# Kernel optimization log

Measured on AMD Instinct MI355X. Metric: run time of the kernel, lower is better.

The kernel has to match this reference:

```python
"""One inference step of a hybrid diffusion / flow-matching backbone (DEPTH layers, shared weights).

Every layer: adaLN-modulated sandwich-normed parallel-head-group token mixer
(MLA attention | chunked spatial-gating MLP | short gated conv, one combined input
projection, one output projection) followed by an adaLN-modulated sandwich-normed
squared-ReLU MLP.

Inputs:
  x_prompt    (BATCH, SEQ, D_MODEL)                  context tokens of new requests
  x_sample    (DEC_BATCH, DEC_SEQ, D_MODEL)          noisy latent tokens (grid, GRID_W columns)
  cache_ckv   (DEC_BATCH, DEPTH, PAST_LEN, KV_LORA)  cached normalised MLA latent of context
  cache_krope (DEC_BATCH, DEPTH, PAST_LEN, QK_ROPE)  cached (unrotated) decoupled rope key of context
  c           (DEC_BATCH, D_MODEL)                   conditioning vector of latent requests
  c_ctx       (D_MODEL,)                             learned constant conditioning of context tokens
  + per-layer weights stacked along a leading DEPTH axis.
Output tuple:
  (y_prompt  (BATCH, SEQ, D_MODEL),
   y_sample  (DEC_BATCH, DEC_SEQ, D_MODEL),
   new_ckv   (BATCH, DEPTH, SEQ, KV_LORA),
   new_krope (BATCH, DEPTH, SEQ, QK_ROPE))
"""
import math
import jax, jax.numpy as jnp
from jax import lax

D_MODEL = 1024
BATCH = 32
SEQ = 256
DEPTH = 4
DEC_BATCH = 4
DEC_SEQ = 1024
PAST_LEN = 512

GRID_W = 64
N_HEADS_A = 4
QK_NOPE = 128
QK_ROPE = 64
V_HEAD = 128
Q_LORA = 384
KV_LORA = 256
WIDTH_A = N_HEADS_A * V_HEAD
ROPE_THETA = 10000.0
WIDTH_B = 256
N_HEADS_B = 4
HEAD_B = WIDTH_B // N_HEADS_B
CHUNK = 128
WIDTH_C = 256
CONV_W = 3
D_FF = 4 * D_MODEL
MIX_WIDTH = WIDTH_A + WIDTH_B + WIDTH_C
IN_SPLITS = (Q_LORA, KV_LORA, QK_ROPE, WIDTH_B, WIDTH_B, WIDTH_C, WIDTH_C, WIDTH_C)
IN_COLS = Q_LORA + KV_LORA + QK_ROPE + 2 * WIDTH_B + 3 * WIDTH_C
N_MOD = 6
EPS = 1e-6


def rmsnorm(x, g):
    xf = x.astype(jnp.float32)
    y = xf * lax.rsqrt(jnp.mean(xf * xf, axis=-1, keepdims=True) + EPS)
    return (y * g.astype(jnp.float32)).astype(x.dtype)


def axial_rope_tables(n_tokens):
    """cos/sin of shape (N, 2, QK_ROPE//4): axis 0 = grid row, axis 1 = grid column."""
    rows = n_tokens // GRID_W
    row = jnp.repeat(jnp.arange(rows, dtype=jnp.float32), GRID_W)
    col = jnp.tile(jnp.arange(GRID_W, dtype=jnp.float32), rows)
    nf = QK_ROPE // 4
    inv = ROPE_THETA ** (-jnp.arange(nf, dtype=jnp.float32) / nf)
    ang = jnp.stack([row[:, None] * inv, col[:, None] * inv], axis=1)
    return jnp.cos(ang), jnp.sin(ang)


def apply_axial_rope(x, cos, sin):
    """x (..., N, QK_ROPE); first half of dims rotated by row, second half by column."""
    xs = x.astype(jnp.float32).reshape(x.shape[:-1] + (2, 2, QK_ROPE // 4))
    x1, x2 = xs[..., 0, :], xs[..., 1, :]
    out = jnp.stack([x1 * cos - x2 * sin, x1 * sin + x2 * cos], axis=-2)
    return out.reshape(x.shape).astype(x.dtype)


def split_projection(z):
    idx, acc = [], 0
    for s in IN_SPLITS[:-1]:
        acc += s
        idx.append(acc)
    return jnp.split(z, idx, axis=-1)


def modulation(cond, w_ada, b_ada):
    """cond (B, D) -> six (B, 1, D) tensors: shift/scale/gate for mixer and for MLP."""
    m = jax.nn.silu(cond) @ w_ada + b_ada
    return jnp.split(m[:, None, :], N_MOD, axis=-1)


def mla_queries(q_c, g_q, w_uq):
    q = jnp.einsum('bnr,rhd->bhnd', rmsnorm(q_c, g_q), w_uq)
    return q[..., :QK_NOPE], q[..., QK_NOPE:]


def mla_keys_values(ckv, w_ukv):
    kv = jnp.einsum('blr,rhd->bhld', ckv, w_ukv)
    return kv[..., :QK_NOPE], kv[..., QK_NOPE:]


def mla_attend(q_nope, q_rope, k_nope, k_rope, v):
    b, _, n, _ = q_nope.shape
    scale = 1.0 / math.sqrt(QK_NOPE + QK_ROPE)
    s = (jnp.einsum('bhnd,bhld->bhnl', q_nope, k_nope)
         + jnp.einsum('bhnd,bld->bhnl', q_rope, k_rope)) * scale
    p = jax.nn.softmax(s.astype(jnp.float32), axis=-1).astype(v.dtype)
    o = jnp.einsum('bhnl,bhld->bnhd', p, v)
    return o.reshape(b, n, WIDTH_A)


def chunk_gmlp(u, v, g_v, w_s, b_s):
    """u * (W_s v + b) with W_s (N_HEADS_B, CHUNK, CHUNK) mixing positions inside each 128-chunk."""
    b, n, _ = v.shape
    vn = rmsnorm(v, g_v).reshape(b, n // CHUNK, CHUNK, N_HEADS_B, HEAD_B)
    mixed = jnp.einsum('hpq,bcqhd->bcphd', w_s, vn) + b_s.T[None, None, :, :, None]
    return u * mixed.reshape(b, n, WIDTH_B)


def short_conv(bg, cg, hh, w_conv):
    """B * centred depthwise width-3 conv(C * h)."""
    n = hh.shape[1]
    z = cg * hh
    pad = CONV_W // 2
    zp = jnp.pad(z, ((0, 0), (pad, pad), (0, 0)))
    y = zp[:, 0:n] * w_conv[0]
    for k in range(1, CONV_W):
        y = y + zp[:, k:k + n] * w_conv[k]
    return bg * y


def trunk_layer(x, cond, ctx_ckv, ctx_krope, rope,
                w_ada, b_ada, g_pre_mix, w_in, g_q, w_uq, g_kv, w_ukv,
                g_v, w_s, b_s, w_conv, w_out, g_post_mix,
                g_pre_ffn, w_ff1, w_ff2, g_post_ffn):
    """Context mode when ctx_ckv is None (no position, attend to self only);
    latent mode otherwise (axial rope, one softmax over cached context keys + latent keys)."""
    sh1, sc1, ga1, sh2, sc2, ga2 = modulation(cond, w_ada, b_ada)
    h = rmsnorm(x, g_pre_mix) * (1.0 + sc1) + sh1
    q_c, ckv_raw, kr, u, v, bg, cg, hh = split_projection(h @ w_in)
    u = jax.nn.gelu(u)
    v = jax.nn.gelu(v)
    ckv = rmsnorm(ckv_raw, g_kv)
    q_nope, q_rope = mla_queries(q_c, g_q, w_uq)
    k_nope, v_a = mla_keys_values(ckv, w_ukv)
    if ctx_ckv is None:
        o_a = mla_attend(q_nope, q_rope, k_nope, kr, v_a)
    else:
        cos, sin = rope
        q_rope = apply_axial_rope(q_rope, cos, sin)
        kr_lat = apply_axial_rope(kr, cos, sin)
        kc_nope, vc = mla_keys_values(ctx_ckv, w_ukv)
        o_a = mla_attend(q_nope, q_rope,
                         jnp.concatenate([kc_nope, k_nope], axis=2),
                         jnp.concatenate([ctx_krope, kr_lat], axis=1),
                         jnp.concatenate([vc, v_a], axis=2))
    o_b = chunk_gmlp(u, v, g_v, w_s, b_s)
    o_c = short_conv(bg, cg, hh, w_conv)
    mix = jnp.concatenate([o_a, o_b, o_c], axis=-1) @ w_out
    x = x + ga1 * rmsnorm(mix, g_post_mix)
    h2 = rmsnorm(x, g_pre_ffn) * (1.0 + sc2) + sh2
    f = jnp.square(jax.nn.relu(h2 @ w_ff1)) @ w_ff2
    x = x + ga2 * rmsnorm(f, g_post_ffn)
    return x, ckv, kr


def setup_inputs(seed: int = 0) -> dict:
    key = jax.random.key(seed)
    ks = jax.random.split(key, 24)
    f32 = jnp.float32

    def nrm(k, shape, scale):
        return jax.random.normal(k, shape, f32) * scale

    def gain(k, shape):
        return 1.0 + 0.02 * jax.random.normal(k, shape, f32)

    return {
        "x_prompt": nrm(ks[0], (BATCH, SEQ, D_MODEL), 1.0),
        "x_sample": nrm(ks[1], (DEC_BATCH, DEC_SEQ, D_MODEL), 1.0),
        "cache_ckv": nrm(ks[2], (DEC_BATCH, DEPTH, PAST_LEN, KV_LORA), 1.0),
        "cache_krope": nrm(ks[3], (DEC_BATCH, DEPTH, PAST_LEN, QK_ROPE), 1.0),
        "c": nrm(ks[4], (DEC_BATCH, D_MODEL), 1.0),
        "c_ctx": nrm(ks[5], (D_MODEL,), 1.0),
        "w_ada": nrm(ks[6], (DEPTH, D_MODEL, N_MOD * D_MODEL), 0.5 * D_MODEL ** -0.5),
        "b_ada": nrm(ks[7], (DEPTH, N_MOD * D_MODEL), 0.02),
        "g_pre_mix": gain(ks[8], (DEPTH, D_MODEL)),
        "w_in": nrm(ks[9], (DEPTH, D_MODEL, IN_COLS), D_MODEL ** -0.5),
        "g_q": gain(ks[10], (DEPTH, Q_LORA)),
        "w_uq": nrm(ks[11], (DEPTH, Q_LORA, N_HEADS_A, QK_NOPE + QK_ROPE), Q_LORA ** -0.5),
        "g_kv": gain(ks[12], (DEPTH, KV_LORA)),
        "w_ukv": nrm(ks[13], (DEPTH, KV_LORA, N_HEADS_A, QK_NOPE + V_HEAD), KV_LORA ** -0.5),
        "g_v": gain(ks[14], (DEPTH, WIDTH_B)),
        "w_s": nrm(ks[15], (DEPTH, N_HEADS_B, CHUNK, CHUNK), CHUNK ** -0.5),
        "b_s": 1.0 + nrm(ks[16], (DEPTH, N_HEADS_B, CHUNK), 0.02),
        "w_conv": nrm(ks[17], (DEPTH, CONV_W, WIDTH_C), CONV_W ** -0.5),
        "w_out": nrm(ks[18], (DEPTH, MIX_WIDTH, D_MODEL), MIX_WIDTH ** -0.5),
        "g_post_mix": gain(ks[19], (DEPTH, D_MODEL)),
        "g_pre_ffn": gain(ks[20], (DEPTH, D_MODEL)),
        "w_ff1": nrm(ks[21], (DEPTH, D_MODEL, D_FF), D_MODEL ** -0.5),
        "w_ff2": nrm(ks[22], (DEPTH, D_FF, D_MODEL), D_FF ** -0.5),
        "g_post_ffn": gain(ks[23], (DEPTH, D_MODEL)),
    }


def reference(x_prompt, x_sample, cache_ckv, cache_krope, c, c_ctx,
              w_ada, b_ada, g_pre_mix, w_in, g_q, w_uq, g_kv, w_ukv,
              g_v, w_s, b_s, w_conv, w_out, g_post_mix,
              g_pre_ffn, w_ff1, w_ff2, g_post_ffn):
    rope = axial_rope_tables(x_sample.shape[1])
    cond_ctx = c_ctx[None, :]
    xp, xs = x_prompt, x_sample
    ckv_list, kr_list = [], []
    for l in range(DEPTH):
        layer_w = (w_ada[l], b_ada[l], g_pre_mix[l], w_in[l], g_q[l], w_uq[l], g_kv[l], w_ukv[l],
                   g_v[l], w_s[l], b_s[l], w_conv[l], w_out[l], g_post_mix[l],
                   g_pre_ffn[l], w_ff1[l], w_ff2[l], g_post_ffn[l])
        xp, ckv_l, kr_l = trunk_layer(xp, cond_ctx, None, None, None, *layer_w)
        ckv_list.append(ckv_l)
        kr_list.append(kr_l)
        xs, _, _ = trunk_layer(xs, c, cache_ckv[:, l], cache_krope[:, l], rope, *layer_w)
    new_ckv = jnp.stack(ckv_list, axis=1)
    new_krope = jnp.stack(kr_list, axis=1)
    return (xp, xs, new_ckv, new_krope)
```

## Files before the change

### kernel.hip

```cpp
#include <hip/hip_runtime.h>
#include <hip/hip_cooperative_groups.h>
#include <cstdio>
namespace cg = cooperative_groups;

#ifndef MK_PER_PHASE
#define MK_PER_PHASE 0
#endif

#ifndef PROBE_DUP
#define PROBE_DUP -1
#endif
#define LAS __attribute__((address_space(3)))
typedef unsigned short bf16;
typedef short bf16x8 __attribute__((ext_vector_type(8)));
typedef float f32x2 __attribute__((ext_vector_type(2)));
typedef float f32x4 __attribute__((ext_vector_type(4)));
typedef float f32x16 __attribute__((ext_vector_type(16)));
typedef unsigned u32x2 __attribute__((ext_vector_type(2)));
typedef unsigned u32x4 __attribute__((ext_vector_type(4)));

constexpr int DM = 1024, NTOK_P = 8192, NTOK_S = 4096, NTOK = 12288, NROWKV = 14336;
constexpr int DEPTH = 4, INC = 1984, DFF = 4096;
constexpr int ZQ = 0, ZCKV = 384, ZKR = 640, ZU = 704, ZV = 960, ZBG = 1216, ZCG = 1472, ZHH = 1728;
constexpr float EPS = 1e-6f;
// ... 305 lines not shown
        *(u32x4*)(WT + (size_t)(n0 + n) * K + k0 + 8 * c) = o; }
    asm volatile("s_waitcnt lgkmcnt(0)" ::: "memory");
}

__device__ __forceinline__ void phase_prologue(const Args& A, LAS unsigned char* lds, int wave) {
    const int lane = fresh_lane(), tid = wave * 64 + lane;
    unsigned char* ws = A.ws;
    const int bid = blockIdx.x, G = gridDim.x;
    { const int gt = bid * 512 + tid;
      if (gt < 32768) { const int n = gt >> 5, a = (gt >> 4) & 1, f = gt & 15; const int pos = a == 0 ? (n >> 6) : (n & 63);
          double inv = 1.0; for (int i = 0; i < f; ++i) inv *= 0.5623413251903491;
          double rev = (double)pos * inv * 0.15915494309189535; rev -= floor(rev);
          const float rf = (float)rev;
          ((float*)(ws + WS_ROPE))[gt] = __builtin_amdgcn_cosf(rf); ((float*)(ws + WS_ROPE))[32768 + gt] = __builtin_amdgcn_sinf(rf); } }
    for (int it = bid; it < 192; it += G) {
        const int l = it / 48, cgp = it % 48;
        LAS float* sl = (LAS float*)lds;
        for (int i = tid; i < 5120; i += 512) { const int ci = i >> 10, k = i & 1023; const float v = ci == 0 ? A.c_ctx[k] : A.c[(ci - 1) * 1024 + k]; sl[i] = v / (1.0f + __expf(-v)); }
        __syncthreads();
        float a0[5], a1[5];
#pragma unroll
        for (int ci = 0; ci < 5; ++ci) { a0[ci] = 0.f; a1[ci] = 0.f; }
        const float* wp = A.w_ada + ((size_t)l * 1024 + wave * 128) * 6144 + cgp * 128 + 2 * lane;
#pragma unroll 8
        for (int kk = 0; kk < 128; ++kk) { const f32x2 wv = *(const f32x2*)(wp + (size_t)kk * 6144); const int k = wave * 128 + kk;
#pragma unroll
            for (int ci = 0; ci < 5; ++ci) { const float s = sl[ci * 1024 + k]; a0[ci] += s * wv.x; a1[ci] += s * wv.y; } }
        LAS float* part = (LAS float*)(lds + 32768);
#pragma unroll
        for (int ci = 0; ci < 5; ++ci) { part[(wave * 5 + ci) * 128 + 2 * lane] = a0[ci]; part[(wave * 5 + ci) * 128 + 2 * lane + 1] = a1[ci]; }
        __syncthreads();
        for (int i = tid; i < 640; i += 512) { const int ci = i >> 7, col = i & 127; float s = 0.f;
#pragma unroll
            for (int w = 0; w < 8; ++w) s += part[(w * 5 + ci) * 128 + col];
            const int gcol = cgp * 128 + col; ((float*)(ws + WS_MOD))[(l * 5 + ci) * 6144 + gcol] = s + A.b_ada[l * 6144 + gcol]; }
        __syncthreads();
    }
    LAS float* scr = (LAS float*)(lds + wave * 16384);
    const int gw = bid * 8 + wave, NGW = G * 8;
    constexpr int I_IN = 16 * 62, I_UQ = 6 * 24, I_UKV = 4 * 32, I_OUT = 16 * 32, I_F1 = 16 * 128, I_F2 = 64 * 32, I_L = I_IN + I_UQ + I_UKV + I_OUT + I_F1 + I_F2;
    for (int it = gw; it < 4 * I_L; it += NGW) {
        const int l = it / I_L; int r = it % I_L;
        if (r < I_IN) { p0_transpose_item(A.w_in + (size_t)l * 1024 * INC, 1024, INC, (bf16*)(ws + WS_WIN) + (size_t)l * 2048 * 1024, scr, r, lane); continue; } r -= I_IN;
        if (r < I_UQ) { p0_transpose_item(A.w_uq + (size_t)l * 384 * 768, 384, 768, (bf16*)(ws + WS_WUQ) + (size_t)l * 768 * 384, scr, r, lane); continue; } r -= I_UQ;
        if (r < I_UKV) { p0_transpose_item(A.w_ukv + (size_t)l * 256 * 1024, 256, 1024, (bf16*)(ws + WS_WUKV) + (size_t)l * 1024 * 256, scr, r, lane); continue; } r -= I_UKV;
        if (r < I_OUT) { p0_transpose_item(A.w_out + (size_t)l * 1024 * 1024, 1024, 1024, (bf16*)(ws + WS_WOUT) + (size_t)l * 1024 * 1024, scr, r, lane); continue; } r -= I_OUT;
        if (r < I_F1) { p0_transpose_item(A.w_ff1 + (size_t)l * 1024 * 4096, 1024, 4096, (bf16*)(ws + WS_WFF1) + (size_t)l * 4096 * 1024, scr, r, lane); continue; } r -= I_F1;
        p0_transpose_item(A.w_ff2 + (size_t)l * 4096 * 1024, 4096, 1024, (bf16*)(ws + WS_WFF2) + (size_t)l * 1024 * 4096, scr, r, lane);
    }
}

__device__ __forceinline__ int cond_of_row(int r) { return r < NTOK_P ? 0 : 1 + ((r - NTOK_P) >> 10); }

__device__ __forceinline__ void norm_mod_store(const f32x4 (&v)[4], const float* g, const float* sc, const float* sh, bf16* hrow, int lane) {
    float ss = 0.f;
#pragma unroll
    for (int j = 0; j < 4; ++j) ss += sumsq4(v[j]);
    const float rstd = 1.0f / sqrtf(wave_sum(ss, lane) * (1.0f / 1024.0f) + EPS);
#pragma unroll
    for (int j = 0; j < 4; ++j) { const int idx = 4 * lane + 256 * j;
        const f32x4 gg = *(const f32x4*)(g + idx), s1 = *(const f32x4*)(sc + idx), s0 = *(const f32x4*)(sh + idx);
        const f32x4 o = v[j] * rstd * gg * (1.0f + s1) + s0;
        *(u32x2*)(hrow + idx) = pk4(o); }
}
__device__ __forceinline__ const float* x_in_row(const Args& A, int r) { return r < NTOK_P ? A.x_prompt + (size_t)r * 1024 : A.x_sample + (size_t)(r - NTOK_P) * 1024; }

__device__ __forceinline__ void phase_pre(const Args& A, int lane, int wave) {
    const int gw = blockIdx.x * 8 + wave, NGW = gridDim.x * 8;
    const float* mod = (const float*)(A.ws + WS_MOD); bf16* H = (bf16*)(A.ws + WS_H);
    for (int r0 = gw; r0 < NTOK; r0 += 2 * NGW) {
        f32x4 v[2][4];
#pragma unroll
        for (int u = 0; u < 2; ++u) { const float* xr = x_in_row(A, r0 + u * NGW);
#pragma unroll
            for (int j = 0; j < 4; ++j) v[u][j] = *(const f32x4*)(xr + 4 * lane + 256 * j); }
#pragma unroll
        for (int u = 0; u < 2; ++u) { const int r = r0 + u * NGW; const float* mb = mod + (size_t)(0 * 5 + cond_of_row(r)) * 6144;
            norm_mod_store(v[u], A.g_pre_mix, mb + 1024, mb, H + (size_t)r * 1024, lane); }
    }
}

__device__ __forceinline__ void phase_post(const Args& A, int l, int which, int lane, int wave) {
    const int gw = blockIdx.x * 8 + wave, NGW = gridDim.x * 8;
    const float* mod = (const float*)(A.ws + WS_MOD); bf16* H = (bf16*)(A.ws + WS_H); const bf16* MIX = (const bf16*)(A.ws + WS_MIX);
    const float* gp = (which == 0 ? A.g_post_mix : A.g_post_ffn) + l * 1024;
    const bool first = (l == 0 && which == 0);
    for (int r0 = gw; r0 < NTOK; r0 += 2 * NGW) {
        f32x4 v[2][4], t[2][4];
#pragma unroll
        for (int u = 0; u < 2; ++u) { const int r = r0 + u * NGW;
            const float* xr = first ? x_in_row(A, r) : A.out + (size_t)r * 1024; const bf16* tr = MIX + (size_t)r * 1024;
#pragma unroll
            for (int j = 0; j < 4; ++j) { v[u][j] = *(const f32x4*)(xr + 4 * lane + 256 * j); t[u][j] = ld4bf(tr + 4 * lane + 256 * j); } }
#pragma unroll
        for (int u = 0; u < 2; ++u) { const int r = r0 + u * NGW;
            const float* ga = mod + (size_t)(l * 5 + cond_of_row(r)) * 6144 + (which == 0 ? 2048 : 5120);
            float ss = 0.f;
#pragma unroll
            for (int j = 0; j < 4; ++j) ss += sumsq4(t[u][j]);
            const float rstd = 1.0f / sqrtf(wave_sum(ss, lane) * (1.0f / 1024.0f) + EPS);
#pragma unroll
            for (int j = 0; j < 4; ++j) { const int idx = 4 * lane + 256 * j;
                const f32x4 gg = *(const f32x4*)(gp + idx), gv = *(const f32x4*)(ga + idx);
                v[u][j] = v[u][j] + gv * (t[u][j] * rstd * gg); } }
#pragma unroll
        for (int u = 0; u < 2; ++u) { const int r = r0 + u * NGW;
#pragma unroll
            for (int j = 0; j < 4; ++j) *(f32x4*)(A.out + (size_t)r * 1024 + 4 * lane + 256 * j) = v[u][j]; }
#pragma unroll
        for (int u = 0; u < 2; ++u) { const int r = r0 + u * NGW; const int ci = cond_of_row(r);
            const float* mb = mod + (size_t)(l * 5 + ci) * 6144;
            if (which == 0) norm_mod_store(v[u], A.g_pre_ffn + l * 1024, mb + 4096, mb + 3072, H + (size_t)r * 1024, lane);
            else if (l < DEPTH - 1) { const float* mb2 = mod + (size_t)((l + 1) * 5 + ci) * 6144; norm_mod_store(v[u], A.g_pre_mix + (l + 1) * 1024, mb2 + 1024, mb2, H + (size_t)r * 1024, lane); } }
    }
}

__device__ __forceinline__ void phase_split(const Args& A, int l, int lane, int wave) {
    const int gw = blockIdx.x * 8 + wave, NGW = gridDim.x * 8;
    unsigned char* ws = A.ws;
    const bf16* Z = (const bf16*)(ws + WS_Z);
    bf16* QN = (bf16*)(ws + WS_QN); bf16* CKVN = (bf16*)(ws + WS_CKVN); bf16* KRB = (bf16*)(ws + WS_KRB); bf16* UG = (bf16*)(ws + WS_UG); bf16* VN = (bf16*)(ws + WS_VN);
    bf16* CC = (bf16*)(ws + WS_CONCAT);
    const float* ropec = (const float*)(ws + WS_ROPE); const float* ropes = ropec + 32768;
    float* out_ckv = A.out + (size_t)NTOK * 1024; float* out_kr = out_ckv + (size_t)32 * 4 * 256 * 256;
    for (int idx = gw; idx < 2048; idx += NGW) { const int r = NTOK + idx, b = idx >> 9, j = idx & 511;
        const f32x4 cv = *(const f32x4*)(A.cache_ckv + ((size_t)(b * 4 + l) * 512 + j) * 256 + 4 * lane);
        const float kv = A.cache_krope[((size_t)(b * 4 + l) * 512 + j) * 64 + lane];
        *(u32x2*)(CKVN + (size_t)r * 256 + 4 * lane) = pk4(cv);
        KRB[(size_t)r * 64 + lane] = (bf16)(cvt_pk_bf16(kv, 0.f) & 0xffffu); }
    const f32x4 gkv = *(const f32x4*)(A.g_kv + l * 256 + 4 * lane), gvv = *(const f32x4*)(A.g_v + l * 256 + 4 * lane);
    const float* wcp = A.w_conv + (size_t)l * 3 * 256 + 4 * lane;
    const f32x4 wc0 = *(const f32x4*)(wcp), wc1 = *(const f32x4*)(wcp + 256), wc2 = *(const f32x4*)(wcp + 512);
    f32x2 gq[3];
#pragma unroll
    for (int j = 0; j < 3; ++j) gq[j] = *(const f32x2*)(A.g_q + l * 384 + 2 * lane + 128 * j);
    for (int r0 = gw; r0 < NTOK; r0 += 2 * NGW) {
        f32x2 q[2][3]; f32x4 cv[2], uu[2], vv[2], bg[2], zc[2], zm[2], zp[2]; float kr[2], cs[2], sn[2];
#pragma unroll
        for (int u = 0; u < 2; ++u) { const int r = r0 + u * NGW; const bf16* z = Z + (size_t)r * INC;
            const bool prompt = r < NTOK_P; const int n = prompt ? (r & 255) : ((r - NTOK_P) & 1023), len = prompt ? 256 : 1024;
#pragma unroll
            for (int j = 0; j < 3; ++j) q[u][j] = ld2bf(z + ZQ + 2 * lane + 128 * j);
            cv[u] = ld4bf(z + ZCKV + 4 * lane); kr[u] = ld1bf(z + ZKR + lane);
            uu[u] = ld4bf(z + ZU + 4 * lane); vv[u] = ld4bf(z + ZV + 4 * lane); bg[u] = ld4bf(z + ZBG + 4 * lane);
            zc[u] = ld4bf(z + ZCG + 4 * lane) * ld4bf(z + ZHH + 4 * lane);
            zm[u] = (f32x4){0.f, 0.f, 0.f, 0.f}; zp[u] = zm[u];
            if (n > 0) zm[u] = ld4bf(z - INC + ZCG + 4 * lane) * ld4bf(z - INC + ZHH + 4 * lane);
            if (n < len - 1) zp[u] = ld4bf(z + INC + ZCG + 4 * lane) * ld4bf(z + INC + ZHH + 4 * lane);
            cs[u] = 1.f; sn[u] = 0.f;
            if (!prompt) { const int a = lane >> 5, f = lane & 15; cs[u] = ropec[n * 32 + a * 16 + f]; sn[u] = ropes[n * 32 + a * 16 + f]; } }
#pragma unroll
        for (int u = 0; u < 2; ++u) { const int r = r0 + u * NGW; const bool prompt = r < NTOK_P; const int n = prompt ? (r & 255) : ((r - NTOK_P) & 1023);
            { float ss = 0.f;
#pragma unroll
              for (int j = 0; j < 3; ++j) ss += q[u][j].x * q[u][j].x + q[u][j].y * q[u][j].y;
              const float rstd = 1.0f / sqrtf(wave_sum(ss, lane) * (1.0f / 384.0f) + EPS);
#pragma unroll
              for (int j = 0; j < 3; ++j) *(unsigned*)(QN + (size_t)r * 384 + 2 * lane + 128 * j) = cvt_pk_bf16(q[u][j].x * rstd * gq[j].x, q[u][j].y * rstd * gq[j].y); }
            { const float rstd = 1.0f / sqrtf(wave_sum(sumsq4(cv[u]), lane) * (1.0f / 256.0f) + EPS);
              const f32x4 c2 = cv[u] * rstd * gkv;
              if (prompt) *(f32x4*)(out_ckv + ((size_t)((r >> 8) * 4 + l) * 256 + n) * 256 + 4 * lane) = c2;
              *(u32x2*)(CKVN + (size_t)r * 256 + 4 * lane) = pk4(c2); }
            { float k2 = kr[u];
              if (prompt) out_kr[((size_t)((r >> 8) * 4 + l) * 256 + n) * 64 + lane] = k2;
              else { const float partner = shx(k2, 16, lane); const int p = (lane >> 4) & 1;
                  k2 = p == 0 ? k2 * cs[u] - partner * sn[u] : partner * sn[u] + k2 * cs[u]; }
              KRB[(size_t)r * 64 + lane] = (bf16)(cvt_pk_bf16(k2, 0.f) & 0xffffu); }
            *(u32x2*)(UG + (size_t)r * 256 + 4 * lane) = pk4(gelu4(uu[u]));
            { f32x4 v = gelu4(vv[u]);
              const float rstd = 1.0f / sqrtf(wave_sum(sumsq4(v), lane) * (1.0f / 256.0f) + EPS);
              *(u32x2*)(VN + (size_t)r * 256 + 4 * lane) = pk4(v * rstd * gvv); }
            { const f32x4 y = zm[u] * wc0 + zc[u] * wc1 + zp[u] * wc2;
              *(u32x2*)(CC + (size_t)r * 1024 + 768 + 4 * lane) = pk4(bg[u] * y); }
        }
    }
}

#define MFMA32(a, b, c) __builtin_amdgcn_mfma_f32_32x32x16_bf16((a), (b), (c), 0, 0, 0)
constexpr int AT_KROW = 400, AT_VROW = 144, AT_KBYTES = 64 * AT_KROW, AT_STAGE = AT_KBYTES + 128 * AT_VROW;
__device__ __forceinline__ void attn_store_tile(const f32x16& ot, float inv, bf16* crow  , int t, int hh) {
#pragma unroll
    for (int g = 0; g < 4; ++g) { u32x2 w; w.x = cvt_pk_bf16(ot[4 * g] * inv, ot[4 * g + 1] * inv); w.y = cvt_pk_bf16(ot[4 * g + 2] * inv, ot[4 * g + 3] * inv);
        *(u32x2*)(crow + 32 * t + 8 * g + 4 * hh) = w; }
}

__device__ __forceinline__ void phase_mixer(const Args& A, int l, LAS unsigned char* lds, int lane_in, int wave) {
    unsigned char* ws = A.ws;
    const bf16* Q = (const bf16*)(ws + WS_Q); const bf16* KN = (const bf16*)(ws + WS_KNOPE); const bf16* KRB = (const bf16*)(ws + WS_KRB);
    const bf16* VTP = (const bf16*)(ws + WS_VTP); const bf16* VTS = (const bf16*)(ws + WS_VTS);
    const bf16* UG = (const bf16*)(ws + WS_UG); const bf16* VN = (const bf16*)(ws + WS_VN);
    bf16* CC = (bf16*)(ws + WS_CONCAT);
    for (int rnd = 0; rnd < 2; ++rnd) {
        int it;
        if (rnd == 0) it = blockIdx.x; else { if (blockIdx.x < 128 || blockIdx.x >= 160) break; it = 256 + (int)blockIdx.x - 128; }
        if (it >= 288) break;
        int lane = lane_in; asm volatile("" : "+v"(lane));
        const int rho = lane & 31, hh = lane >> 5, tid = wave * 64 + lane;
        if (it < 192) {
            int h, q0, keys, nkeys, split, rowA, rowB; const bf16* vt;
            if (it < 64) { const int b = it >> 4, qt = it & 3; h = (it >> 2) & 3;
                q0 = NTOK_P + b * 1024 + qt * 256 + wave * 32; keys = 1536; nkeys = 1536; split = 512; rowA = NTOK + b * 512; rowB = NTOK_P + b * 1024;
                vt = VTS + (size_t)((b * 4 + h) * 128) * 1536; }
            else { const int i2 = it - 64, b = i2 >> 2; h = i2 & 3; q0 = b * 256 + wave * 32; keys = 256; nkeys = 256; split = 0; rowA = 0; rowB = b * 256;
                vt = VTP + (size_t)((b * 4 + h) * 128) * 256; }
            bf16x8 qf[12];
            { const bf16* qp = Q + (size_t)(q0 + rho) * 768 + h * 192 + 8 * hh;
#pragma unroll
              for (int ks = 0; ks < 12; ++ks) qf[ks] = *(const bf16x8*)(qp + 16 * ks); }
            f32x16 o[4];
#pragma unroll
            for (int t = 0; t < 4; ++t)
#pragma unroll
                for (int i = 0; i < 16; ++i) o[t][i] = 0.f;
            float m = -1e30f, lsum = 0.f;
            int kslot[2], kcol[2], vd[2], vc[2];
#pragma unroll
            for (int j = 0; j < 2; ++j) { const int c = tid + 512 * j, kap = c >> 4; kcol[j] = c & 15;
                kslot[j] = (kap & 32) + (kap & 3) + 4 * ((kap >> 4) & 1) + 8 * ((kap >> 2) & 3);
                vd[j] = c >> 3; vc[j] = c & 7; }
            const int rkap = tid >> 3, rc8 = tid & 7, rslot = (rkap & 32) + (rkap & 3) + 4 * ((rkap >> 4) & 1) + 8 * ((rkap >> 2) & 3);
            u32x4 sk[2], sr, sv[2];
#define AT_GLOAD(k0) do { const int rb_ = (k0) < split ? rowA + (k0) : rowB + ((k0) - split); \
                _Pragma("unroll") for (int j = 0; j < 2; ++j) sk[j] = *(const u32x4*)(KN + (size_t)(rb_ + ((tid + 512 * j) >> 4)) * 512 + h * 128 + kcol[j] * 8); \
                sr = *(const u32x4*)(KRB + (size_t)(rb_ + rkap) * 64 + rc8 * 8); \
                _Pragma("unroll") for (int j = 0; j < 2; ++j) sv[j] = *(const u32x4*)(vt + (size_t)vd[j] * keys + (k0) + vc[j] * 8); } while (0)
#define AT_SWRITE(buf) do { LAS unsigned char* sb_ = lds + (buf) * AT_STAGE; \
                _Pragma("unroll") for (int j = 0; j < 2; ++j) *(LAS u32x4*)(sb_ + kslot[j] * AT_KROW + kcol[j] * 16) = sk[j]; \
                *(LAS u32x4*)(sb_ + rslot * AT_KROW + 256 + rc8 * 16) = sr; \
                _Pragma("unroll") for (int j = 0; j < 2; ++j) *(LAS u32x4*)(sb_ + AT_KBYTES + vd[j] * AT_VROW + vc[j] * 16) = sv[j]; } while (0)
            AT_GLOAD(0); AT_SWRITE(0);
            __syncthreads();
            const int ntile = nkeys >> 6;
            for (int tI = 0; tI < ntile; ++tI) {
                if (tI + 1 < ntile) AT_GLOAD((tI + 1) * 64);
                const LAS unsigned char* sb = lds + (tI & 1) * AT_STAGE;
#pragma unroll
                for (int blk = 0; blk < 2; ++blk) {
                    const LAS unsigned char* kp = sb + (32 * blk + rho) * AT_KROW + hh * 16;
                    f32x16 sc;
#pragma unroll
                    for (int i = 0; i < 16; ++i) sc[i] = 0.f;
#pragma unroll
                    for (int ks = 0; ks < 12; ++ks) sc = MFMA32(*(const LAS bf16x8*)(kp + ks * 32), qf[ks], sc);
                    float mx = sc[0];
#pragma unroll
                    for (int i = 1; i < 16; ++i) mx = fmaxf(mx, sc[i]);
                    mx = fmaxf(mx, shx(mx, 32, lane));
                    const float mn = fmaxf(m, mx), alpha = __builtin_amdgcn_exp2f(m - mn);
                    float ps = 0.f;
#pragma unroll
                    for (int i = 0; i < 16; ++i) { sc[i] = __builtin_amdgcn_exp2f(sc[i] - mn); ps += sc[i]; }
                    lsum = lsum * alpha + ps; m = mn;
#pragma unroll
                    for (int t = 0; t < 4; ++t) o[t] = o[t] * alpha;
                    bf16x8 pb[2];
#pragma unroll
                    for (int s2 = 0; s2 < 2; ++s2) { u32x4 w; w.x = cvt_pk_bf16(sc[8 * s2 + 0], sc[8 * s2 + 1]); w.y = cvt_pk_bf16(sc[8 * s2 + 2], sc[8 * s2 + 3]); w.z = cvt_pk_bf16(sc[8 * s2 + 4], sc[8 * s2 + 5]); w.w = cvt_pk_bf16(sc[8 * s2 + 6], sc[8 * s2 + 7]);
                        pb[s2] = __builtin_bit_cast(bf16x8, w); }
                    const LAS unsigned char* vp = sb + AT_KBYTES + rho * AT_VROW + (32 * blk + 16 * hh) * 2;
#pragma unroll
                    for (int t = 0; t < 4; ++t)
#pragma unroll
                        for (int s2 = 0; s2 < 2; ++s2) o[t] = MFMA32(*(const LAS bf16x8*)(vp + 32 * t * AT_VROW + 16 * s2), pb[s2], o[t]);
                }
                if (tI + 1 < ntile) AT_SWRITE((tI + 1) & 1);
                __syncthreads();
            }
#undef AT_GLOAD
#undef AT_SWRITE
            lsum += shx(lsum, 32, lane);
            const float inv = 1.0f / lsum; bf16* crow = CC + (size_t)(q0 + rho) * 1024 + h * 128;
#pragma unroll
            for (int t = 0; t < 4; ++t) attn_store_tile(o[t], inv, crow, t, hh);
        } else {
            const int c = it - 192;
            LAS bf16* vnT = (LAS bf16*)lds;
#pragma unroll
            for (int pass = 0; pass < 8; ++pass) { const int id = tid + 512 * pass, qq = id >> 5, c8 = (id & 31) * 8;
                const bf16x8 v = *(const bf16x8*)(VN + (size_t)(c * 128 + qq) * 256 + c8);
#pragma unroll
                for (int j = 0; j < 8; ++j) vnT[(c8 + j) * 136 + qq] = (bf16)v[j]; }
            __syncthreads();
            const int hd = wave & 3, ph = wave >> 2;
#pragma unroll
            for (int pp = 0; pp < 2; ++pp) { const int pt = 2 * ph + pp;
                f32x16 acc[2];
#pragma unroll
                for (int d = 0; d < 2; ++d)
#pragma unroll
                    for (int i = 0; i < 16; ++i) acc[d][i] = 0.f;
                const float* wrow = A.w_s + ((size_t)(l * 4 + hd) * 128 + 32 * pt + rho) * 128 + 8 * hh;
                f32x4 wv[16];
#pragma unroll
                for (int ks = 0; ks < 8; ++ks) { wv[2 * ks] = *(const f32x4*)(wrow + 16 * ks); wv[2 * ks + 1] = *(const f32x4*)(wrow + 16 * ks + 4); }
#pragma unroll
                for (int ks = 0; ks < 8; ++ks) { const f32x4 w0 = wv[2 * ks], w1 = wv[2 * ks + 1];
                    u32x4 w; w.x = cvt_pk_bf16(w0.x, w0.y); w.y = cvt_pk_bf16(w0.z, w0.w); w.z = cvt_pk_bf16(w1.x, w1.y); w.w = cvt_pk_bf16(w1.z, w1.w);
                    const bf16x8 af = __builtin_bit_cast(bf16x8, w);
#pragma unroll
                    for (int d = 0; d < 2; ++d) { const bf16x8 bfr = *(const LAS bf16x8*)(vnT + (hd * 64 + 32 * d + rho) * 136 + 16 * ks + 8 * hh); acc[d] = MFMA32(af, bfr, acc[d]); } }
                float bs[16]; bf16 ugv[2][16];
#pragma unroll
                for (int i = 0; i < 16; ++i) { const int p = 32 * pt + (i & 3) + 8 * (i >> 2) + 4 * hh; bs[i] = A.b_s[(l * 4 + hd) * 128 + p];
#pragma unroll
                    for (int d = 0; d < 2; ++d) ugv[d][i] = UG[((size_t)c * 128 + p) * 256 + hd * 64 + 32 * d + rho]; }
#pragma unroll
                for (int d = 0; d < 2; ++d) { const int col = hd * 64 + 32 * d + rho;
#pragma unroll
                    for (int i = 0; i < 16; ++i) { const int p = 32 * pt + (i & 3) + 8 * (i >> 2) + 4 * hh; const size_t row = (size_t)c * 128 + p;
                        const float mixed = acc[d][i] + bs[i];
                        const float ug = __uint_as_float((unsigned)ugv[d][i] << 16);
                        CC[row * 1024 + 512 + col] = (bf16)(cvt_pk_bf16(ug * mixed, 0.f) & 0xffffu); } }
            }
            __syncthreads();
        }
    }
}

__global__ void __launch_bounds__(512, 2) fwd_megakernel(Args A) {
    extern __shared__ __attribute__((aligned(16))) unsigned char smem[];
    LAS unsigned char* lds = (LAS unsigned char*)smem;
    const int wave0 = __builtin_amdgcn_readfirstlane((int)threadIdx.x >> 6);
    unsigned* const bar = (unsigned*)(A.ws + WS_BAR);
    volatile LAS unsigned* const barst = (volatile LAS unsigned*)(lds + LDS_BARST);
    const unsigned xcc = xb_xcc_id();
    if (wave0 == 0) { const int l0 = fresh_lane(); if (l0 < 2) barst[l0] = 0u; if (l0 == 0 && A.ph_hi - A.ph_lo > 1) (void)xb_add(&bar[XB_XCNT(xcc)], 1u); }
    __syncthreads();
    if (A.ph_lo < 0) cg::this_grid().sync();
    bool dup_done = false; (void)dup_done;
    for (int ph = A.ph_lo; ph < A.ph_hi; ++ph) {
        const int wave = wave0;
#define LANE fresh_lane()
#define TID (wave * 64 + fresh_lane())
        unsigned char* ws = A.ws; asm volatile("" : "+s"(ws));
        if (ph == 0) phase_prologue(A, lds, wave);
        else if (ph == 1) phase_pre(A, LANE, wave);
        else {
            const int l = (ph - 2) / 9, k = (ph - 2) % 9;
            const int G = gridDim.x, bid = blockIdx.x;
            if (k == 0) {
                pg8::Gemm g{(const bf16*)(ws + WS_H), (const bf16*)(ws + WS_WIN) + (size_t)l * 2048 * 1024, NTOK, 2048, 1024}; pg8::StaticOrder S; S.init(NTOK, 2048, G, bid);
                EpiB16<0> E{(bf16*)(ws + WS_Z), INC, INC}; pg8::gemm_phase<EpiB16<0>, pg8::StaticOrder>(lds, g, S, E, TID);
            } else if (k == 1) phase_split(A, l, LANE, wave);
            else if (k == 2) {
                { pg8::Gemm g{(const bf16*)(ws + WS_QN), (const bf16*)(ws + WS_WUQ) + (size_t)l * 768 * 384, NTOK, 768, 384}; pg8::StaticOrder S; S.init(NTOK, 768, G, bid);
                  EpiQ E{(bf16*)(ws + WS_Q), (const float*)(ws + WS_ROPE), (const float*)(ws + WS_ROPE) + 32768}; pg8::gemm_phase<EpiQ, pg8::StaticOrder>(lds, g, S, E, TID); }
                                { pg8::Gemm g{(const bf16*)(ws + WS_CKVN), (const bf16*)(ws + WS_WUKV) + (size_t)l * 1024 * 256, NROWKV, 1024, 256}; pg8::StaticOrder S; S.init(NROWKV, 1024, G, (bid + G - 144 % G) % G);
                  EpiKV E{(bf16*)(ws + WS_KNOPE), (bf16*)(ws + WS_VTP), (bf16*)(ws + WS_VTS)}; pg8::gemm_phase<EpiKV, pg8::StaticOrder>(lds, g, S, E, TID); }
            } else if (k == 3) phase_mixer(A, l, lds, LANE, wave);
            else if (k == 4 || k == 7) {
                const bool o = (k == 4);
                pg8::Gemm g{(const bf16*)(ws + (o ? WS_CONCAT : WS_ACT)), o ? (const bf16*)(ws + WS_WOUT) + (size_t)l * 1024 * 1024 : (const bf16*)(ws + WS_WFF2) + (size_t)l * 1024 * 4096, NTOK, 1024, o ? 1024 : 4096};
                pg8::StaticOrder S; S.init(NTOK, 1024, G, bid);
                EpiB16<0> E{(bf16*)(ws + WS_MIX), 1024, 1024}; pg8::gemm_phase<EpiB16<0>, pg8::StaticOrder>(lds, g, S, E, TID);
            } else if (k == 5) phase_post(A, l, 0, LANE, wave);
            else if (k == 6) {
                pg8::Gemm g{(const bf16*)(ws + WS_H), (const bf16*)(ws + WS_WFF1) + (size_t)l * 4096 * 1024, NTOK, 4096, 1024}; pg8::StaticOrder S; S.init(NTOK, 4096, G, bid);
                EpiB16<1> E{(bf16*)(ws + WS_ACT), 4096, 4096}; pg8::gemm_phase<EpiB16<1>, pg8::StaticOrder>(lds, g, S, E, TID);
            } else phase_post(A, l, 1, LANE, wave);
        }
        if (ph + 1 < A.ph_hi) xcd_barrier(bar, xcc, barst, wave == 0 && fresh_lane() == 0);
#if PROBE_DUP >= 0
        {
            bool again = false;
            if (PROBE_DUP == 100) { if (ph + 1 < A.ph_hi) xcd_barrier(bar, xcc, barst, wave == 0 && fresh_lane() == 0); }
            else if (!dup_done) {
                const int kk = ph >= 2 ? (ph - 2) % 9 : -1;
                if (PROBE_DUP == 50) again = (ph == 0);
                else if (PROBE_DUP == 60) again = (kk == 0 || kk == 2 || kk == 4 || kk == 6 || kk == 7);
                else again = (kk == PROBE_DUP);
            }
            if (again) { dup_done = true; --ph; } else dup_done = false;
        }
#endif
    }
}

constexpr int N_PHASES = 2 + 9 * DEPTH;

extern "C" void kernel_launch(void* const* d_in, const int* in_sizes, int n_in, void* d_out, int out_size, void* d_ws, size_t ws_size, hipStream_t stream) {
    static int grid = 0;
    if (grid == 0) {
        if (n_in != 24 || ws_size < WS_END || in_sizes[9] != DEPTH * 1024 * INC) { fprintf(stderr, "kernel_launch: unexpected problem (n_in %d, ws %zu, w_in %d)\n", n_in, ws_size, n_in > 9 ? in_sizes[9] : -1); grid = -1; return; }
        int dev = 0, cus = 0, per_cu = 0;
        hipGetDevice(&dev); hipDeviceGetAttribute(&cus, hipDeviceAttributeMultiprocessorCount, dev);
        if (hipFuncSetAttribute((const void*)fwd_megakernel, hipFuncAttributeMaxDynamicSharedMemorySize, LDS_BYTES) != hipSuccess) { fprintf(stderr, "kernel_launch: hipFuncSetAttribute failed\n"); grid = -1; return; }
        if (hipOccupancyMaxActiveBlocksPerMultiprocessor(&per_cu, (const void*)fwd_megakernel, 512, LDS_BYTES) != hipSuccess || per_cu < 1) { fprintf(stderr, "kernel_launch: occupancy query says %d\n", per_cu); per_cu = 1; }
        (void)hipGetLastError();
        grid = cus * 1;
        fprintf(stderr, "kernel_launch: grid %d (cus %d, per_cu %d)\n", grid, cus, per_cu);
    }
    if (grid < 0) return;
    if (hipMemsetAsync((char*)d_ws + WS_BAR, 0, 16384, stream) != hipSuccess) { fprintf(stderr, "kernel_launch: memset failed\n"); return; }
    Args a{};
    const float** ap = (const float**)&a;
    for (int i = 0; i < 24; ++i) ap[i] = (const float*)d_in[i];
    a.out = (float*)d_out; a.ws = (unsigned char*)d_ws;
#if MK_PER_PHASE
    for (int ph = 0; ph < N_PHASES; ++ph) { a.ph_lo = ph; a.ph_hi = ph + 1; hipLaunchKernelGGL(fwd_megakernel, dim3(grid), dim3(512), LDS_BYTES, stream, a); }
#else
    a.ph_lo = 0; a.ph_hi = N_PHASES;
    void* args[] = {&a};
    hipError_t e = hipLaunchCooperativeKernel((const void*)fwd_megakernel, dim3(grid), dim3(512), args, LDS_BYTES, stream);
    if (e != hipSuccess) fprintf(stderr, "kernel_launch: cooperative launch failed: %s (grid %d)\n", hipGetErrorString(e), grid);
#endif
}
```

Baseline: 2.120 ms.

## Split heavy attention keys across wave halves, stage norm vectors in LDS

The heavy sample-attention work items are re-partitioned so each block handles 128 query rows with the two wave halves splitting the key blocks. Their partial softmax states are merged through LDS, which raises the item count so more blocks are busy. The attention key loop is manually double-buffered with inline-asm global loads and explicit vmcnt waits, and the score MFMA chain is split into two accumulators. The pre/post norm phases now preload gain and modulation vectors into LDS per block, and the post phase fuses its store loops. This adds extra barriers, an LDS merge step and fragile asm-based waitcnt handling.

```diff
diff --git a/kernel.hip b/kernel.hip
--- a/kernel.hip
+++ b/kernel.hip
@@ -381,22 +381,29 @@
 
 __device__ __forceinline__ int cond_of_row(int r) { return r < NTOK_P ? 0 : 1 + ((r - NTOK_P) >> 10); }
 
-__device__ __forceinline__ void norm_mod_store(const f32x4 (&v)[4], const float* g, const float* sc, const float* sh, bf16* hrow, int lane) {
+__device__ __forceinline__ void norm_mod_store(const f32x4 (&v)[4], const LAS float* g, const LAS float* sc, const LAS float* sh, bf16* hrow, int lane) {
     float ss = 0.f;
 #pragma unroll
     for (int j = 0; j < 4; ++j) ss += sumsq4(v[j]);
     const float rstd = 1.0f / sqrtf(wave_sum(ss, lane) * (1.0f / 1024.0f) + EPS);
 #pragma unroll
     for (int j = 0; j < 4; ++j) { const int idx = 4 * lane + 256 * j;
-        const f32x4 gg = *(const f32x4*)(g + idx), s1 = *(const f32x4*)(sc + idx), s0 = *(const f32x4*)(sh + idx);
+        const f32x4 gg = *(const LAS f32x4*)(g + idx), s1 = *(const LAS f32x4*)(sc + idx), s0 = *(const LAS f32x4*)(sh + idx);
         const f32x4 o = v[j] * rstd * gg * (1.0f + s1) + s0;
         *(u32x2*)(hrow + idx) = pk4(o); }
 }
 __device__ __forceinline__ const float* x_in_row(const Args& A, int r) { return r < NTOK_P ? A.x_prompt + (size_t)r * 1024 : A.x_sample + (size_t)(r - NTOK_P) * 1024; }
-
-__device__ __forceinline__ void phase_pre(const Args& A, int lane, int wave) {
+__device__ __forceinline__ void fill_vec(LAS float* dst, const float* src, int tid) { if (tid < 256) *(LAS f32x4*)(dst + 4 * tid) = *(const f32x4*)(src + 4 * tid); }
+
+__device__ __forceinline__ void phase_pre(const Args& A, LAS unsigned char* lds, int lane, int wave) {
     const int gw = blockIdx.x * 8 + wave, NGW = gridDim.x * 8;
     const float* mod = (const float*)(A.ws + WS_MOD); bf16* H = (bf16*)(A.ws + WS_H);
+    LAS float* P = (LAS float*)lds;
+    { const int t2 = (wave & 3) * 64 + lane, hv = wave >> 2;
+      for (int v = hv; v < 11; v += 2) { const float* src = v == 0 ? A.g_pre_mix : (v <= 5 ? mod + (size_t)(v - 1) * 6144 + 1024 : mod + (size_t)(v - 6) * 6144);
+          const int slot = v == 0 ? 1 : (v <= 5 ? 7 + (v - 1) : 12 + (v - 6));
+          *(LAS f32x4*)(P + slot * 1024 + 4 * t2) = *(const f32x4*)(src + 4 * t2); } }
+    __syncthreads();
     for (int r0 = gw; r0 < NTOK; r0 += 2 * NGW) {
         f32x4 v[2][4];
 #pragma unroll
@@ -404,16 +411,27 @@
 #pragma unroll
             for (int j = 0; j < 4; ++j) v[u][j] = *(const f32x4*)(xr + 4 * lane + 256 * j); }
 #pragma unroll
-        for (int u = 0; u < 2; ++u) { const int r = r0 + u * NGW; const float* mb = mod + (size_t)(0 * 5 + cond_of_row(r)) * 6144;
-            norm_mod_store(v[u], A.g_pre_mix, mb + 1024, mb, H + (size_t)r * 1024, lane); }
-    }
-}
-
-__device__ __forceinline__ void phase_post(const Args& A, int l, int which, int lane, int wave) {
+        for (int u = 0; u < 2; ++u) { const int r = r0 + u * NGW, ci = cond_of_row(r);
+            norm_mod_store(v[u], P + 1024, P + (7 + ci) * 1024, P + (12 + ci) * 1024, H + (size_t)r * 1024, lane); }
+    }
+    __syncthreads();
+}
+
+__device__ __forceinline__ void phase_post(const Args& A, int l, int which, LAS unsigned char* lds, int lane, int wave) {
     const int gw = blockIdx.x * 8 + wave, NGW = gridDim.x * 8;
     const float* mod = (const float*)(A.ws + WS_MOD); bf16* H = (bf16*)(A.ws + WS_H); const bf16* MIX = (const bf16*)(A.ws + WS_MIX);
-    const float* gp = (which == 0 ? A.g_post_mix : A.g_post_ffn) + l * 1024;
-    const bool first = (l == 0 && which == 0);
+    const bool first = (l == 0 && which == 0), has_h = (which == 0) || (l < DEPTH - 1);
+    LAS float* P = (LAS float*)lds;
+    { const int t2 = (wave & 3) * 64 + lane, hv = wave >> 2;
+      const int l2 = which == 0 ? l : l + 1;
+      for (int v = hv; v < 17; v += 2) { const float* src;
+          if (v == 0) src = (which == 0 ? A.g_post_mix : A.g_post_ffn) + l * 1024;
+          else if (v == 1) src = which == 0 ? A.g_pre_ffn + l * 1024 : A.g_pre_mix + (l2 < DEPTH ? l2 : l) * 1024;
+          else if (v < 7) src = mod + (size_t)(l * 5 + (v - 2)) * 6144 + (which == 0 ? 2048 : 5120);
+          else if (v < 12) src = mod + (size_t)((l2 < DEPTH ? l2 : l) * 5 + (v - 7)) * 6144 + (which == 0 ? 4096 : 1024);
+          else src = mod + (size_t)((l2 < DEPTH ? l2 : l) * 5 + (v - 12)) * 6144 + (which == 0 ? 3072 : 0);
+          *(LAS f32x4*)(P + v * 1024 + 4 * t2) = *(const f32x4*)(src + 4 * t2); } }
+    __syncthreads();
     for (int r0 = gw; r0 < NTOK; r0 += 2 * NGW) {
         f32x4 v[2][4], t[2][4];
 #pragma unroll
@@ -422,26 +440,22 @@
 #pragma unroll
             for (int j = 0; j < 4; ++j) { v[u][j] = *(const f32x4*)(xr + 4 * lane + 256 * j); t[u][j] = ld4bf(tr + 4 * lane + 256 * j); } }
 #pragma unroll
-        for (int u = 0; u < 2; ++u) { const int r = r0 + u * NGW;
-            const float* ga = mod + (size_t)(l * 5 + cond_of_row(r)) * 6144 + (which == 0 ? 2048 : 5120);
+        for (int u = 0; u < 2; ++u) { const int r = r0 + u * NGW; const LAS float* ga = P + (2 + cond_of_row(r)) * 1024;
             float ss = 0.f;
 #pragma unroll
             for (int j = 0; j < 4; ++j) ss += sumsq4(t[u][j]);
             const float rstd = 1.0f / sqrtf(wave_sum(ss, lane) * (1.0f / 1024.0f) + EPS);
 #pragma unroll
             for (int j = 0; j < 4; ++j) { const int idx = 4 * lane + 256 * j;
-                const f32x4 gg = *(const f32x4*)(gp + idx), gv = *(const f32x4*)(ga + idx);
-                v[u][j] = v[u][j] + gv * (t[u][j] * rstd * gg); } }
-#pragma unroll
-        for (int u = 0; u < 2; ++u) { const int r = r0 + u * NGW;
-#pragma unroll
-            for (int j = 0; j < 4; ++j) *(f32x4*)(A.out + (size_t)r * 1024 + 4 * lane + 256 * j) = v[u][j]; }
-#pragma unroll
-        for (int u = 0; u < 2; ++u) { const int r = r0 + u * NGW; const int ci = cond_of_row(r);
-            const float* mb = mod + (size_t)(l * 5 + ci) * 6144;
-            if (which == 0) norm_mod_store(v[u], A.g_pre_ffn + l * 1024, mb + 4096, mb + 3072, H + (size_t)r * 1024, lane);
-            else if (l < DEPTH - 1) { const float* mb2 = mod + (size_t)((l + 1) * 5 + ci) * 6144; norm_mod_store(v[u], A.g_pre_mix + (l + 1) * 1024, mb2 + 1024, mb2, H + (size_t)r * 1024, lane); } }
-    }
+                const f32x4 gg = *(const LAS f32x4*)(P + idx), gv = *(const LAS f32x4*)(ga + idx);
+                v[u][j] = v[u][j] + gv * (t[u][j] * rstd * gg);
+                *(f32x4*)(A.out + (size_t)r * 1024 + idx) = v[u][j]; } }
+        if (has_h) {
+#pragma unroll
+            for (int u = 0; u < 2; ++u) { const int r = r0 + u * NGW, ci = cond_of_row(r);
+                norm_mod_store(v[u], P + 1024, P + (7 + ci) * 1024, P + (12 + ci) * 1024, H + (size_t)r * 1024, lane); } }
+    }
+    __syncthreads();
 }
 
 __device__ __forceinline__ void phase_split(const Args& A, int l, int lane, int wave) {
@@ -519,18 +533,24 @@
     const bf16* VTP = (const bf16*)(ws + WS_VTP); const bf16* VTS = (const bf16*)(ws + WS_VTS);
     const bf16* UG = (const bf16*)(ws + WS_UG); const bf16* VN = (const bf16*)(ws + WS_VN);
     bf16* CC = (bf16*)(ws + WS_CONCAT);
-    for (int rnd = 0; rnd < 2; ++rnd) {
+#ifndef PROBE_MIX
+#define PROBE_MIX 0
+#endif
+    for (int rnd = 0; rnd < (PROBE_MIX ? 3 : 2); ++rnd) {
         int it;
-        if (rnd == 0) it = blockIdx.x; else { if (blockIdx.x < 128 || blockIdx.x >= 160) break; it = 256 + (int)blockIdx.x - 128; }
-        if (it >= 288) break;
+        if (rnd == 0) it = blockIdx.x; else if (rnd == 1) { if (blockIdx.x < 128 || blockIdx.x >= 224) continue; it = 256 + (int)blockIdx.x - 128; }
+        else { if (PROBE_MIX == 1) { if (blockIdx.x >= 128) break; it = blockIdx.x; } else if (PROBE_MIX == 2) { if (blockIdx.x < 128) break; it = blockIdx.x; } else { if (blockIdx.x < 128 || blockIdx.x >= 224) break; it = 256 + (int)blockIdx.x - 128; } }
+        if (it >= 352) break;
         int lane = lane_in; asm volatile("" : "+v"(lane));
         const int rho = lane & 31, hh = lane >> 5, tid = wave * 64 + lane;
-        if (it < 192) {
+        if (it < 256) {
             int h, q0, keys, nkeys, split, rowA, rowB; const bf16* vt;
-            if (it < 64) { const int b = it >> 4, qt = it & 3; h = (it >> 2) & 3;
-                q0 = NTOK_P + b * 1024 + qt * 256 + wave * 32; keys = 1536; nkeys = 1536; split = 512; rowA = NTOK + b * 512; rowB = NTOK_P + b * 1024;
+            const bool heavy = it < 128;
+            if (heavy) {
+                const int xj = it >> 3, pr = 2 * (it & 7) + (xj >> 3), b = pr >> 2, qt = xj & 7; h = pr & 3;
+                q0 = NTOK_P + b * 1024 + qt * 128 + (wave & 3) * 32; keys = 1536; nkeys = 1536; split = 512; rowA = NTOK + b * 512; rowB = NTOK_P + b * 1024;
                 vt = VTS + (size_t)((b * 4 + h) * 128) * 1536; }
-            else { const int i2 = it - 64, b = i2 >> 2; h = i2 & 3; q0 = b * 256 + wave * 32; keys = 256; nkeys = 256; split = 0; rowA = 0; rowB = b * 256;
+            else { const int i2 = it - 128, b = i2 >> 2; h = i2 & 3; q0 = b * 256 + wave * 32; keys = 256; nkeys = 256; split = 0; rowA = 0; rowB = b * 256;
                 vt = VTP + (size_t)((b * 4 + h) * 128) * 256; }
             bf16x8 qf[12];
             { const bf16* qp = Q + (size_t)(q0 + rho) * 768 + h * 192 + 8 * hh;
@@ -548,29 +568,37 @@
                 kslot[j] = (kap & 32) + (kap & 3) + 4 * ((kap >> 4) & 1) + 8 * ((kap >> 2) & 3);
                 vd[j] = c >> 3; vc[j] = c & 7; }
             const int rkap = tid >> 3, rc8 = tid & 7, rslot = (rkap & 32) + (rkap & 3) + 4 * ((rkap >> 4) & 1) + 8 * ((rkap >> 2) & 3);
-            u32x4 sk[2], sr, sv[2];
-#define AT_GLOAD(k0) do { const int rb_ = (k0) < split ? rowA + (k0) : rowB + ((k0) - split); \
-                _Pragma("unroll") for (int j = 0; j < 2; ++j) sk[j] = *(const u32x4*)(KN + (size_t)(rb_ + ((tid + 512 * j) >> 4)) * 512 + h * 128 + kcol[j] * 8); \
-                sr = *(const u32x4*)(KRB + (size_t)(rb_ + rkap) * 64 + rc8 * 8); \
-                _Pragma("unroll") for (int j = 0; j < 2; ++j) sv[j] = *(const u32x4*)(vt + (size_t)vd[j] * keys + (k0) + vc[j] * 8); } while (0)
-#define AT_SWRITE(buf) do { LAS unsigned char* sb_ = lds + (buf) * AT_STAGE; \
+            u32x4 skA[2], srA, svA[2], skB[2], srB, svB[2];
+#define AT_GLD16(dst, ptr) asm volatile("global_load_dwordx4 %0, %1, off" : "=v"(dst) : "v"(ptr) : "memory")
+#define AT_GLOAD(sk, sr, sv, k0) do { const int rb_ = (k0) < split ? rowA + (k0) : rowB + ((k0) - split); \
+                _Pragma("unroll") for (int j = 0; j < 2; ++j) AT_GLD16(sk[j], KN + (size_t)(rb_ + ((tid + 512 * j) >> 4)) * 512 + h * 128 + kcol[j] * 8); \
+                AT_GLD16(sr, KRB + (size_t)(rb_ + rkap) * 64 + rc8 * 8); \
+                _Pragma("unroll") for (int j = 0; j < 2; ++j) AT_GLD16(sv[j], vt + (size_t)vd[j] * keys + (k0) + vc[j] * 8); } while (0)
+#define AT_WAIT5(sk, sr, sv) asm volatile("s_waitcnt vmcnt(5)" : "+v"(sk[0]), "+v"(sk[1]), "+v"(sr), "+v"(sv[0]), "+v"(sv[1]) :: "memory")
+#define AT_SWRITE(sk, sr, sv, buf) do { LAS unsigned char* sb_ = lds + (buf) * AT_STAGE; \
                 _Pragma("unroll") for (int j = 0; j < 2; ++j) *(LAS u32x4*)(sb_ + kslot[j] * AT_KROW + kcol[j] * 16) = sk[j]; \
                 *(LAS u32x4*)(sb_ + rslot * AT_KROW + 256 + rc8 * 16) = sr; \
                 _Pragma("unroll") for (int j = 0; j < 2; ++j) *(LAS u32x4*)(sb_ + AT_KBYTES + vd[j] * AT_VROW + vc[j] * 16) = sv[j]; } while (0)
-            AT_GLOAD(0); AT_SWRITE(0);
+            const int ntile = nkeys >> 6;
+            const int blk_lo = heavy ? (wave >> 2) : 0, blk_hi = heavy ? blk_lo + 1 : 2;
+#pragma unroll
+            for (int ks = 0; ks < 12; ++ks) asm volatile("" :: "v"(qf[ks]));
+            asm volatile("s_waitcnt vmcnt(0)" ::: "memory");
+            AT_GLOAD(skA, srA, svA, 0); AT_GLOAD(skB, srB, svB, 64);
+            AT_WAIT5(skA, srA, svA);
+            AT_SWRITE(skA, srA, svA, 0);
             __syncthreads();
-            const int ntile = nkeys >> 6;
-            for (int tI = 0; tI < ntile; ++tI) {
-                if (tI + 1 < ntile) AT_GLOAD((tI + 1) * 64);
-                const LAS unsigned char* sb = lds + (tI & 1) * AT_STAGE;
-#pragma unroll
-                for (int blk = 0; blk < 2; ++blk) {
+            for (int tI = 0; tI < ntile; tI += 2) {
+                AT_GLOAD(skA, srA, svA, (tI + 2 < ntile ? tI + 2 : tI) * 64);
+                { const LAS unsigned char* sb = lds;
+                for (int blk = blk_lo; blk < blk_hi; ++blk) {
                     const LAS unsigned char* kp = sb + (32 * blk + rho) * AT_KROW + hh * 16;
-                    f32x16 sc;
-#pragma unroll
-                    for (int i = 0; i < 16; ++i) sc[i] = 0.f;
-#pragma unroll
-                    for (int ks = 0; ks < 12; ++ks) sc = MFMA32(*(const LAS bf16x8*)(kp + ks * 32), qf[ks], sc);
+                    f32x16 sc, scb;
+#pragma unroll
+                    for (int i = 0; i < 16; ++i) { sc[i] = 0.f; scb[i] = 0.f; }
+#pragma unroll
+                    for (int ks = 0; ks < 12; ks += 2) { sc = MFMA32(*(const LAS bf16x8*)(kp + ks * 32), qf[ks], sc); scb = MFMA32(*(const LAS bf16x8*)(kp + ks * 32 + 32), qf[ks + 1], scb); }
+                    sc = sc + scb;
                     float mx = sc[0];
 #pragma unroll
                     for (int i = 1; i < 16; ++i) mx = fmaxf(mx, sc[i]);
@@ -592,20 +620,82 @@
 #pragma unroll
                         for (int s2 = 0; s2 < 2; ++s2) o[t] = MFMA32(*(const LAS bf16x8*)(vp + 32 * t * AT_VROW + 16 * s2), pb[s2], o[t]);
                 }
-                if (tI + 1 < ntile) AT_SWRITE((tI + 1) & 1);
+                }
+                AT_WAIT5(skB, srB, svB);
+                AT_SWRITE(skB, srB, svB, 1);
+                __syncthreads();
+                AT_GLOAD(skB, srB, svB, (tI + 3 < ntile ? tI + 3 : tI + 1) * 64);
+                { const LAS unsigned char* sb = lds + AT_STAGE;
+                for (int blk = blk_lo; blk < blk_hi; ++blk) {
+                    const LAS unsigned char* kp = sb + (32 * blk + rho) * AT_KROW + hh * 16;
+                    f32x16 sc, scb;
+#pragma unroll
+                    for (int i = 0; i < 16; ++i) { sc[i] = 0.f; scb[i] = 0.f; }
+#pragma unroll
+                    for (int ks = 0; ks < 12; ks += 2) { sc = MFMA32(*(const LAS bf16x8*)(kp + ks * 32), qf[ks], sc); scb = MFMA32(*(const LAS bf16x8*)(kp + ks * 32 + 32), qf[ks + 1], scb); }
+                    sc = sc + scb;
+                    float mx = sc[0];
+#pragma unroll
+                    for (int i = 1; i < 16; ++i) mx = fmaxf(mx, sc[i]);
+                    mx = fmaxf(mx, shx(mx, 32, lane));
+                    const float mn = fmaxf(m, mx), alpha = __builtin_amdgcn_exp2f(m - mn);
+                    float ps = 0.f;
+#pragma unroll
+                    for (int i = 0; i < 16; ++i) { sc[i] = __builtin_amdgcn_exp2f(sc[i] - mn); ps += sc[i]; }
+                    lsum = lsum * alpha + ps; m = mn;
+#pragma unroll
+                    for (int t = 0; t < 4; ++t) o[t] = o[t] * alpha;
+                    bf16x8 pb[2];
+#pragma unroll
+                    for (int s2 = 0; s2 < 2; ++s2) { u32x4 w; w.x = cvt_pk_bf16(sc[8 * s2 + 0], sc[8 * s2 + 1]); w.y = cvt_pk_bf16(sc[8 * s2 + 2], sc[8 * s2 + 3]); w.z = cvt_pk_bf16(sc[8 * s2 + 4], sc[8 * s2 + 5]); w.w = cvt_pk_bf16(sc[8 * s2 + 6], sc[8 * s2 + 7]);
+                        pb[s2] = __builtin_bit_cast(bf16x8, w); }
+                    const LAS unsigned char* vp = sb + AT_KBYTES + rho * AT_VROW + (32 * blk + 16 * hh) * 2;
+#pragma unroll
+                    for (int t = 0; t < 4; ++t)
+#pragma unroll
+                        for (int s2 = 0; s2 < 2; ++s2) o[t] = MFMA32(*(const LAS bf16x8*)(vp + 32 * t * AT_VROW + 16 * s2), pb[s2], o[t]);
+                }
+                }
+                AT_WAIT5(skA, srA, svA);
+                AT_SWRITE(skA, srA, svA, 0);
                 __syncthreads();
             }
+            asm volatile("s_waitcnt vmcnt(0)" : "+v"(skB[0]), "+v"(skB[1]), "+v"(srB), "+v"(svB[0]), "+v"(svB[1]) :: "memory");
+            __syncthreads();
 #undef AT_GLOAD
+#undef AT_GLD16
+#undef AT_WAIT5
 #undef AT_SWRITE
             lsum += shx(lsum, 32, lane);
-            const float inv = 1.0f / lsum; bf16* crow = CC + (size_t)(q0 + rho) * 1024 + h * 128;
-#pragma unroll
-            for (int t = 0; t < 4; ++t) attn_store_tile(o[t], inv, crow, t, hh);
+            bf16* crow = CC + (size_t)(q0 + rho) * 1024 + h * 128;
+            if (!heavy) { const float inv = 1.0f / lsum;
+#pragma unroll
+                for (int t = 0; t < 4; ++t) attn_store_tile(o[t], inv, crow, t, hh);
+            } else {
+                const int half = wave >> 2;
+                LAS float* mine = (LAS float*)(lds + wave * 8704);
+                LAS const float* theirs = (LAS const float*)(lds + (wave ^ 4) * 8704);
+#pragma unroll
+                for (int t2 = 0; t2 < 2; ++t2)
+#pragma unroll
+                    for (int i = 0; i < 16; ++i) mine[(t2 * 16 + i) * 64 + lane] = half == 0 ? o[2 + t2][i] : o[t2][i];
+                if (hh == 0) { mine[2048 + rho] = m; mine[2080 + rho] = lsum; }
+                __syncthreads();
+                const float mp = theirs[2048 + rho], lp = theirs[2080 + rho];
+                const float mg = fmaxf(m, mp), wo = __builtin_amdgcn_exp2f(m - mg), wp = __builtin_amdgcn_exp2f(mp - mg);
+                const float inv = 1.0f / (wo * lsum + wp * lp);
+#pragma unroll
+                for (int t2 = 0; t2 < 2; ++t2) { f32x16 acc;
+#pragma unroll
+                    for (int i = 0; i < 16; ++i) acc[i] = wo * (half == 0 ? o[t2][i] : o[2 + t2][i]) + wp * theirs[(t2 * 16 + i) * 64 + lane];
+                    attn_store_tile(acc, inv, crow, half * 2 + t2, hh); }
+                __syncthreads();
+            }
         } else {
-            const int c = it - 192;
+            const int c = it - 256;
             LAS bf16* vnT = (LAS bf16*)lds;
 #pragma unroll
-            for (int pass = 0; pass < 8; ++pass) { const int id = tid + 512 * pass, qq = id >> 5, c8 = (id & 31) * 8;
+            for (int pass = 0; pass < 8; ++pass) { const int u = wave + 8 * pass, qq = (u & 1) * 64 + lane, c8 = (u >> 1) * 8;
                 const bf16x8 v = *(const bf16x8*)(VN + (size_t)(c * 128 + qq) * 256 + c8);
 #pragma unroll
                 for (int j = 0; j < 8; ++j) vnT[(c8 + j) * 136 + qq] = (bf16)v[j]; }
@@ -663,7 +753,7 @@
 #define TID (wave * 64 + fresh_lane())
         unsigned char* ws = A.ws; asm volatile("" : "+s"(ws));
         if (ph == 0) phase_prologue(A, lds, wave);
-        else if (ph == 1) phase_pre(A, LANE, wave);
+        else if (ph == 1) phase_pre(A, lds, LANE, wave);
         else {
             const int l = (ph - 2) / 9, k = (ph - 2) % 9;
             const int G = gridDim.x, bid = blockIdx.x;
@@ -682,11 +772,11 @@
                 pg8::Gemm g{(const bf16*)(ws + (o ? WS_CONCAT : WS_ACT)), o ? (const bf16*)(ws + WS_WOUT) + (size_t)l * 1024 * 1024 : (const bf16*)(ws + WS_WFF2) + (size_t)l * 1024 * 4096, NTOK, 1024, o ? 1024 : 4096};
                 pg8::StaticOrder S; S.init(NTOK, 1024, G, bid);
                 EpiB16<0> E{(bf16*)(ws + WS_MIX), 1024, 1024}; pg8::gemm_phase<EpiB16<0>, pg8::StaticOrder>(lds, g, S, E, TID);
-            } else if (k == 5) phase_post(A, l, 0, LANE, wave);
+            } else if (k == 5) phase_post(A, l, 0, lds, LANE, wave);
             else if (k == 6) {
                 pg8::Gemm g{(const bf16*)(ws + WS_H), (const bf16*)(ws + WS_WFF1) + (size_t)l * 4096 * 1024, NTOK, 4096, 1024}; pg8::StaticOrder S; S.init(NTOK, 4096, G, bid);
                 EpiB16<1> E{(bf16*)(ws + WS_ACT), 4096, 4096}; pg8::gemm_phase<EpiB16<1>, pg8::StaticOrder>(lds, g, S, E, TID);
-            } else phase_post(A, l, 1, LANE, wave);
+            } else phase_post(A, l, 1, lds, LANE, wave);
         }
         if (ph + 1 < A.ph_hi) xcd_barrier(bar, xcc, barst, wave == 0 && fresh_lane() == 0);
 #if PROBE_DUP >= 0
```

Result: faster. 2.002 ms (-5.6%).
